# Kernel optimization log

Hardware: AMD Instinct MI355X
Metric: run time of the kernel (lower is better)

Reference implementation:

```python
"""Hybrid streaming-encoder trunk: 2 interleaved layers with post-LN DeepNorm residuals and Hymba-style meta tokens.

Layer i uses token mixer (i mod 2): layer 0 is a multi-scale causal pooling mixer (PoolFormer style), layer 1 is
forgetting attention (FoX). Each token mixer is followed by a dense SwiGLU FFN. Every sub-layer is applied as
h <- LayerNorm(alpha * h + sublayer(h)).

Inputs:
  x           (BATCH, SEQ, D_MODEL)                    frame features
  meta_tokens (N_META, D_MODEL)                        learned prefix tokens
  pool_w      (N_POOL_LAYERS, N_POOL_GROUPS, C, C)     per-group linear maps, C = D_MODEL / 4
  pool_scale  (N_POOL_LAYERS, D_MODEL)                 per-channel scale
  fox_w_in    (N_FOX_LAYERS, D_MODEL, 3*D_MODEL + N_HEADS)  single combined q/k/v/forget projection
  fox_b_f     (N_FOX_LAYERS, N_HEADS)                  forget-gate bias
  fox_w_o     (N_FOX_LAYERS, D_MODEL, D_MODEL)         attention output projection
  ffn_w_gate, ffn_w_up (DEPTH, D_MODEL, D_FF); ffn_w_down (DEPTH, D_FF, D_MODEL)
  ln_g, ln_b  (DEPTH, 2, D_MODEL)                      post-norm gains / biases (after mixer, after FFN)
Output: (BATCH, SEQ, D_MODEL); the meta-token positions are dropped.
"""
import jax, jax.numpy as jnp
from jax import lax

D_MODEL = 1024
BATCH = 8
SEQ = 4096
DEPTH = 2

CHUNK = 64
Q_BLOCK = 2 * CHUNK
N_META = 16
N_MIXERS = 2
POOL_WINDOWS = (2, 4, 8, 16)
N_POOL_GROUPS = len(POOL_WINDOWS)
POOL_GROUP = D_MODEL // N_POOL_GROUPS
MAX_WINDOW = max(POOL_WINDOWS)
N_HEADS = 16
HEAD_DIM = D_MODEL // N_HEADS
D_FF = -(-8 * D_MODEL // (3 * 256)) * 256
N_POOL_LAYERS = (DEPTH + 1) // 2
N_FOX_LAYERS = DEPTH // 2
DN_ALPHA = (2.0 * DEPTH) ** 0.25
DN_BETA = (8.0 * DEPTH) ** -0.25
LN_EPS = 1e-5


def layer_norm(x, g, b):
    xf = x.astype(jnp.float32)
    mu = jnp.mean(xf, axis=-1, keepdims=True)
    var = jnp.mean(jnp.square(xf - mu), axis=-1, keepdims=True)
    y = (xf - mu) * lax.rsqrt(var + LN_EPS)
    return (y * g.astype(jnp.float32) + b.astype(jnp.float32)).astype(x.dtype)


def pool_mixer(x, w_grp, scale):
    """Multi-scale trailing-mean pooling minus identity, per-group linear map, per-channel scale.
    x (B, L, D); w_grp (G, C, C); scale (D,)."""
    B, L, D = x.shape
    xf = x.astype(jnp.float32)
    P = jnp.pad(jnp.cumsum(xf, axis=1), ((0, 0), (MAX_WINDOW, 0), (0, 0)))
    t1 = jnp.arange(1, L + 1, dtype=jnp.float32)
    groups = []
    for g, w in enumerate(POOL_WINDOWS):
        sl = slice(g * POOL_GROUP, (g + 1) * POOL_GROUP)
        win_sum = P[:, MAX_WINDOW:MAX_WINDOW + L, sl] - P[:, MAX_WINDOW - w:MAX_WINDOW - w + L, sl]
        cnt = jnp.minimum(t1, float(w))[None, :, None]
        groups.append(win_sum / cnt - xf[:, :, sl])
    y = jnp.stack(groups, axis=2).astype(x.dtype)
    y = jnp.einsum('blgc,gce->blge', y, w_grp).reshape(B, L, D)
    return y * scale


def fox_mixer(x, w_in, b_f, w_o):
    """Forgetting attention: softmax(q k^T / sqrt(d) + c_t - c_s) with c = cumsum(log sigmoid(w_f x + b_f)),
    strictly causal per frame, swept over 128-query blocks. x (B, L, D)."""
    B, L, D = x.shape
    proj = jnp.einsum('bld,de->ble', x, w_in)
    q, k, v, f_logit = jnp.split(proj, [D, 2 * D, 3 * D], axis=-1)
    to_heads = lambda t: t.reshape(B, L, N_HEADS, HEAD_DIM).transpose(0, 2, 1, 3)
    q, k, v = to_heads(q), to_heads(k), to_heads(v)
    log_f = jax.nn.log_sigmoid((f_logit + b_f).astype(jnp.float32))
    c = jnp.cumsum(log_f, axis=1).transpose(0, 2, 1)
    Lp = -(-L // Q_BLOCK) * Q_BLOCK
    pad = Lp - L
    padl = lambda t: jnp.pad(t, ((0, 0), (0, 0), (0, pad), (0, 0)))
    q, k, v = padl(q), padl(k), padl(v)
    c = jnp.pad(c, ((0, 0), (0, 0), (0, pad)))
    scale = HEAD_DIM ** -0.5
    neg = jnp.finfo(jnp.float32).min
    outs = []
    for qb in range(Lp // Q_BLOCK):
        q0, q1 = qb * Q_BLOCK, (qb + 1) * Q_BLOCK
        s = jnp.einsum('bhqd,bhkd->bhqk', q[:, :, q0:q1], k[:, :, :q1],
                       preferred_element_type=jnp.float32) * scale
        s = s + c[:, :, q0:q1, None] - c[:, :, None, :q1]
        mask = jnp.arange(q0, q1)[:, None] >= jnp.arange(q1)[None, :]
        s = jnp.where(mask[None, None], s, neg)
        p = jax.nn.softmax(s, axis=-1).astype(v.dtype)
        outs.append(jnp.einsum('bhqk,bhkd->bhqd', p, v[:, :, :q1]))
    o = jnp.concatenate(outs, axis=2)[:, :, :L]
    o = o.transpose(0, 2, 1, 3).reshape(B, L, D)
    return jnp.einsum('bld,de->ble', o, w_o)


def swiglu(x, w_gate, w_up, w_down):
    hg = jnp.einsum('bld,df->blf', x, w_gate)
    hu = jnp.einsum('bld,df->blf', x, w_up)
    return jnp.einsum('blf,fd->bld', jax.nn.silu(hg) * hu, w_down)


def setup_inputs(seed: int = 0) -> dict:
    key = jax.random.key(seed)
    ks = jax.random.split(key, 16)
    nrm = lambda k, shp: jax.random.normal(k, shp, dtype=jnp.float32)
    D, H, C, F = D_MODEL, N_HEADS, POOL_GROUP, D_FF
    x = nrm(ks[0], (BATCH, SEQ, D))
    meta_tokens = nrm(ks[1], (N_META, D))
    pool_w = nrm(ks[2], (N_POOL_LAYERS, N_POOL_GROUPS, C, C)) * (C ** -0.5) * DN_BETA
    pool_scale = 1.0 + 0.02 * nrm(ks[3], (N_POOL_LAYERS, D))
    w_qk = nrm(ks[4], (N_FOX_LAYERS, D, 2 * D)) * (D ** -0.5)
    w_v = nrm(ks[5], (N_FOX_LAYERS, D, D)) * (D ** -0.5) * DN_BETA
    w_f = nrm(ks[6], (N_FOX_LAYERS, D, H)) * (D ** -0.5)
    fox_w_in = jnp.concatenate([w_qk, w_v, w_f], axis=-1)
    fox_b_f = 2.0 + 0.1 * nrm(ks[7], (N_FOX_LAYERS, H))
    fox_w_o = nrm(ks[8], (N_FOX_LAYERS, D, D)) * (D ** -0.5) * DN_BETA
    ffn_w_gate = nrm(ks[9], (DEPTH, D, F)) * (D ** -0.5) * DN_BETA
    ffn_w_up = nrm(ks[10], (DEPTH, D, F)) * (D ** -0.5) * DN_BETA
    ffn_w_down = nrm(ks[11], (DEPTH, F, D)) * (F ** -0.5) * DN_BETA
    ln_g = 1.0 + 0.02 * nrm(ks[12], (DEPTH, 2, D))
    ln_b = 0.02 * nrm(ks[13], (DEPTH, 2, D))
    return {"x": x, "meta_tokens": meta_tokens, "pool_w": pool_w, "pool_scale": pool_scale,
            "fox_w_in": fox_w_in, "fox_b_f": fox_b_f, "fox_w_o": fox_w_o,
            "ffn_w_gate": ffn_w_gate, "ffn_w_up": ffn_w_up, "ffn_w_down": ffn_w_down,
            "ln_g": ln_g, "ln_b": ln_b}


def reference(x, meta_tokens, pool_w, pool_scale, fox_w_in, fox_b_f, fox_w_o,
              ffn_w_gate, ffn_w_up, ffn_w_down, ln_g, ln_b):
    B = x.shape[0]
    meta = jnp.broadcast_to(meta_tokens[None].astype(x.dtype), (B, N_META, D_MODEL))
    h = jnp.concatenate([meta, x], axis=1)
    for i in range(DEPTH):
        j = i // N_MIXERS
        if i % N_MIXERS == 0:
            m = pool_mixer(h, pool_w[j], pool_scale[j])
        else:
            m = fox_mixer(h, fox_w_in[j], fox_b_f[j], fox_w_o[j])
        h = layer_norm(DN_ALPHA * h + m, ln_g[i, 0], ln_b[i, 0])
        f = swiglu(h, ffn_w_gate[i], ffn_w_up[i], ffn_w_down[i])
        h = layer_norm(DN_ALPHA * h + f, ln_g[i, 1], ln_b[i, 1])
    return h[:, N_META:]
```

## Files before the change

kernel.hip:

```cpp
#include <hip/hip_runtime.h>
#include <hip/hip_cooperative_groups.h>
#include <cstdio>
#include <cstdint>
namespace cg = cooperative_groups;

#define LAS __attribute__((address_space(3)))
typedef unsigned short bf16_t;
typedef short bf16x8 __attribute__((ext_vector_type(8)));
typedef short s16x4 __attribute__((ext_vector_type(4)));
typedef float f32x4 __attribute__((ext_vector_type(4)));
typedef float f32x2 __attribute__((ext_vector_type(2)));
typedef float f32x16 __attribute__((ext_vector_type(16)));
typedef unsigned u32x4 __attribute__((ext_vector_type(4)));
typedef unsigned u32x2 __attribute__((ext_vector_type(2)));
typedef __bf16 bf16x2_t __attribute__((ext_vector_type(2)));

constexpr int BATCH = 8, SEQ = 4096, NMETA = 16, LSEQ = SEQ + NMETA;
constexpr int D = 1024, DFF = 2816, NH = 16, HD = 64;
constexpr int M = BATCH * LSEQ;
constexpr int MP = 33024;
constexpr int LPAD = 4352, PADF = 240;
constexpr int MA = BATCH * LPAD;
constexpr int NIN = 3328;
constexpr float ALPHA = 1.41421356237309515f;
constexpr float LN_EPS = 1e-5f;
constexpr float LOG2E = 1.4426950408889634f;
constexpr float QSCALE = 0.125f * LOG2E;
constexpr float NEGBIG = -1e30f;

constexpr size_t MiB = 1u << 20;
constexpr size_t WS_CTL = 0;
constexpr size_t WS_WPOOL = 1 * MiB, WS_WGU0 = 2 * MiB, WS_WD0 = 13 * MiB, WS_WIN = 19 * MiB, WS_WO = 26 * MiB, WS_WGU1 = 28 * MiB, WS_WD1 = 39 * MiB;
constexpr size_t WS_H = 48 * MiB;
constexpr size_t WS_HB = 177 * MiB;
constexpr size_t WS_ACT = 242 * MiB;
constexpr size_t WS_Q = 242 * MiB, WS_K = 310 * MiB, WS_V = 378 * MiB;
constexpr size_t WS_LF = 446 * MiB;
constexpr size_t WS_C2 = 449 * MiB;
constexpr size_t WS_END = 452 * MiB;
static_assert(WS_H + (size_t)MP * D * 4 <= WS_HB && WS_HB + (size_t)MP * D * 2 <= WS_ACT && WS_ACT + (size_t)MP * DFF * 2 <= WS_LF, "ws map");
static_assert(WS_Q + (size_t)MA * D * 2 <= WS_K && WS_K + (size_t)MA * D * 2 <= WS_V && WS_V + (size_t)MA * D * 2 <= WS_LF, "ws map 2");
static_assert(WS_V - WS_K == WS_K - WS_Q && WS_LF + (size_t)M * 16 * 4 <= WS_C2 && WS_C2 + (size_t)128 * LPAD * 4 <= WS_END, "ws map 3");

constexpr int LDS_BYTES = 135168;
constexpr int LDSCTL_OFF = 131072;


__device__ __forceinline__ int lane_id_asm() { int l; asm volatile("v_mbcnt_lo_u32_b32 %0, -1, 0\n\tv_mbcnt_hi_u32_b32 %0, -1, %0" : "=v"(l)); return l; }
__device__ __forceinline__ void grid_bar(unsigned* ctr, unsigned target, int wave) {
    asm volatile("s_waitcnt vmcnt(0)" ::: "memory");
    __syncthreads();
    if (wave == 0 && lane_id_asm() == 0) {
        __builtin_amdgcn_fence(__ATOMIC_RELEASE, "agent");
        asm volatile("s_waitcnt vmcnt(0)" ::: "memory");
        __hip_atomic_fetch_add(ctr, 1u, __ATOMIC_RELAXED, __HIP_MEMORY_SCOPE_AGENT);
        while (__hip_atomic_load(ctr, __ATOMIC_RELAXED, __HIP_MEMORY_SCOPE_AGENT) < target) __builtin_amdgcn_s_sleep(2);
        __builtin_amdgcn_fence(__ATOMIC_ACQUIRE, "agent");
        asm volatile("s_waitcnt vmcnt(0)" ::: "memory");
    }
    __syncthreads();
}

namespace pg8 {
constexpr int BM = 256, BK = 64, HALF = 128, HTB = HALF * BK * 2, NXCD = 8, WGM = 8;
__host__ __device__ __forceinline__ int lds_byte(int r, int c) { const int st = (r >> 4) * 2 + (c >> 5), rr = r & 15, cc = c & 31, ob = rr * 64 + cc * 2; return st * 1024 + (ob ^ (((ob >> 9) & 1) << 5)); }
__host__ __device__ __forceinline__ void stage_rc(int b, int& R, int& C) { const int st = b / 1024, sb = b % 1024, swz = sb ^ (((sb >> 9) & 1) << 5); R = (st >> 1) * 16 + swz / 64; C = (st & 1) * 32 + (swz % 64) / 2; }
__host__ __device__ __forceinline__ int perm32(int rho) { const int n = rho >> 4, i = rho & 15; return 8 * (i >> 2) + 4 * n + (i & 3); }

struct Unit { int pm, pn; };
struct Gemm { const bf16_t* A; const bf16_t* Bt; int lda, ldb, K, a_pn_bytes; };

struct StaticOrder {
    int nM, nN, nwg, G, c;
    __device__ void init(int M_, int N_, int G_, int c_) { nM = M_ / BM; nN = N_ / BM; nwg = nM * nN; G = G_; c = c_; }
    __device__ bool next(int i, Unit& u) const {
        const long L = (long)i * G + c; if (L >= nwg) return false;
        int wgid = (int)L; { const int q = nwg / NXCD, r = nwg % NXCD, xcd = wgid % NXCD, off = wgid / NXCD; wgid = (xcd < r ? xcd * (q + 1) : r * (q + 1) + (xcd - r) * q) + off; }
        const int nig = WGM * nN, gid = wgid / nig, fm = gid * WGM, gsz = (nM - fm) < WGM ? (nM - fm) : WGM;
        u.pm = fm + ((wgid % nig) % gsz); u.pn = (wgid % nig) / gsz; return true;
    }
};

template <class Epi, class Sched, bool ALIGN_EPI>
__device__ __forceinline__ void gemm_phase(LAS unsigned char* lds, const Gemm g, const Sched& S, const Epi& E, const int wid) {
    const int lane = lane_id_asm(), tid = wid * 64 + lane;
    const int wr = wid >> 2, wc = wid & 3, fr = lane & 15, fq = lane >> 4;
    const int nt = g.K / BK;
    unsigned voffA[2], voffB[2];
#pragma unroll
    for (int i = 0; i < 2; ++i) { int R, C; stage_rc(tid * 16 + i * 8192, R, C); const int Rb = (R & ~31) + perm32(R & 31);
        voffA[i] = (unsigned)(R * g.lda + C) * 2u; voffB[i] = (unsigned)(Rb * g.ldb + C) * 2u; }
    const size_t kstep = (size_t)(BK * 2);
    const size_t hA = (size_t)HALF * g.lda * 2, hB = (size_t)HALF * g.ldb * 2, tA = 2 * hA, tB = 2 * hB;
    const unsigned ldsw = (unsigned)wid * 1024u;
    const int aoff = lds_byte(wr * 64 + fr, fq * 8), boff = lds_byte(wc * 32 + fr, fq * 8);
#define PG8_SA(b, h) (((b) * 2 + (h)) * HTB)
#define PG8_SB(b, h) ((4 + (b) * 2 + (h)) * HTB)
#define PG8_STAGE(bufoff, gbase, voff) do { _Pragma("unroll") for (int _i = 0; _i < 2; ++_i) \
        __builtin_amdgcn_global_load_lds((const unsigned*)((const char*)(gbase) + (voff)[_i]), (LAS unsigned*)(lds + (bufoff) + ldsw + _i * 8192), 16, 0, 0); } while (0)
#define PG8_LDA(dst, b, h) do { _Pragma("unroll") for (int m = 0; m < 4; ++m) _Pragma("unroll") for (int k = 0; k < 2; ++k) dst[m][k] = *(const LAS bf16x8*)(lds + PG8_SA(b, h) + aoff + m * 2048 + k * 1024); } while (0)
#define PG8_LDB(dst, b, h) do { _Pragma("unroll") for (int n = 0; n < 2; ++n) _Pragma("unroll") for (int k = 0; k < 2; ++k) dst[n][k] = *(const LAS bf16x8*)(lds + PG8_SB(b, h) + boff + n * 2048 + k * 1024); } while (0)
#define PG8_MMA(ai, bj, At, Bt) do { __builtin_amdgcn_s_setprio(1); _Pragma("unroll") for (int m = 0; m < 4; ++m) _Pragma("unroll") for (int n = 0; n < 2; ++n) _Pragma("unroll") for (int k = 0; k < 2; ++k) \
        acc[ai][bj][m][n] = __builtin_amdgcn_mfma_f32_16x16x32_bf16(Bt[n][k], At[m][k], acc[ai][bj][m][n], 0, 0, 0); __builtin_amdgcn_s_setprio(0); } while (0)
#define PG8_WAIT_V(n) asm volatile("s_waitcnt vmcnt(" #n ")" ::: "memory")
#define PG8_WAIT_L(n) asm volatile("s_waitcnt lgkmcnt(" #n ")" ::: "memory")
#define PG8_BAR __builtin_amdgcn_s_barrier()
#define PG8_SCHED __builtin_amdgcn_sched_barrier(0)
    Unit cur, nxt; int ui = 0;
    if (!S.next(0, cur)) return;
    f32x4 acc[2][2][4][2];
#pragma unroll
    for (int a = 0; a < 2; ++a)
#pragma unroll
        for (int b = 0; b < 2; ++b)
#pragma unroll
            for (int m = 0; m < 4; ++m)
#pragma unroll
                for (int n = 0; n < 2; ++n) acc[a][b][m][n] = (f32x4){0.f, 0.f, 0.f, 0.f};
    bf16x8 At[4][2], B0[2][2], B1[2][2];
    const char* cA = (const char*)g.A + (size_t)cur.pm * tA + (size_t)cur.pn * g.a_pn_bytes; const char* cB = (const char*)g.Bt + (size_t)cur.pn * tB;
    PG8_STAGE(PG8_SB(0, 0), cB, voffB); PG8_STAGE(PG8_SB(0, 1), cB + hB, voffB); PG8_STAGE(PG8_SA(0, 0), cA, voffA); PG8_STAGE(PG8_SA(0, 1), cA + hA, voffA);
    if (wr == 1) PG8_BAR;
    PG8_WAIT_V(2); PG8_BAR;
    PG8_STAGE(PG8_SB(1, 0), cB + kstep, voffB); PG8_STAGE(PG8_SA(1, 0), cA + kstep, voffA); PG8_STAGE(PG8_SB(1, 1), cB + hB + kstep, voffB);
    PG8_WAIT_V(6); PG8_BAR;
    for (;;) {
        const bool has_next = S.next(ui + 1, nxt);
        const char* nA = has_next ? (const char*)g.A + (size_t)nxt.pm * tA + (size_t)nxt.pn * g.a_pn_bytes : cA; const char* nB = has_next ? (const char*)g.Bt + (size_t)nxt.pn * tB : cB;
        for (int t = 0; t < nt; t += 2) {
            const bool last = (t == nt - 2);
            const char* a1 = cA + (size_t)(t + 1) * kstep;
            const char* a2 = last ? nA : cA + (size_t)(t + 2) * kstep; const char* b2 = last ? nB : cB + (size_t)(t + 2) * kstep;
            const char* a3 = a2 + kstep; const char* b3 = b2 + kstep;
            PG8_LDB(B0, 0, 0); PG8_LDB(B1, 0, 1); PG8_SCHED; PG8_LDA(At, 0, 0); PG8_STAGE(PG8_SA(1, 1), a1 + hA, voffA);
            PG8_WAIT_V(8); PG8_WAIT_L(0); PG8_BAR; PG8_MMA(0, 0, At, B0); PG8_MMA(0, 1, At, B1); PG8_BAR; PG8_SCHED;
            PG8_LDA(At, 0, 1); PG8_STAGE(PG8_SB(0, 0), b2, voffB); PG8_STAGE(PG8_SB(0, 1), b2 + hB, voffB); PG8_STAGE(PG8_SA(0, 0), a2, voffA);
            PG8_WAIT_V(8); PG8_WAIT_L(0); PG8_BAR; PG8_MMA(1, 0, At, B0); PG8_MMA(1, 1, At, B1); PG8_BAR; PG8_SCHED;
            PG8_LDB(B0, 1, 0); PG8_LDB(B1, 1, 1); PG8_SCHED; PG8_LDA(At, 1, 0); PG8_STAGE(PG8_SA(0, 1), a2 + hA, voffA);
            PG8_WAIT_V(8); PG8_WAIT_L(0); PG8_BAR; PG8_MMA(0, 0, At, B0); PG8_MMA(0, 1, At, B1); PG8_BAR; PG8_SCHED;
            PG8_LDA(At, 1, 1); PG8_STAGE(PG8_SB(1, 0), b3, voffB); PG8_STAGE(PG8_SB(1, 1), b3 + hB, voffB); PG8_STAGE(PG8_SA(1, 0), a3, voffA);
            PG8_WAIT_V(8); PG8_WAIT_L(0); PG8_BAR; PG8_MMA(1, 0, At, B0); PG8_MMA(1, 1, At, B1); PG8_BAR; PG8_SCHED;
        }
        if constexpr (ALIGN_EPI) { if (wr == 0) PG8_BAR; }
        E(acc, cur, wr, wc, fr, fq);
        if (!has_next) break;
#pragma unroll
        for (int a = 0; a < 2; ++a)
#pragma unroll
            for (int b = 0; b < 2; ++b)
#pragma unroll
                for (int m = 0; m < 4; ++m)
#pragma unroll
                    for (int n = 0; n < 2; ++n) acc[a][b][m][n] = (f32x4){0.f, 0.f, 0.f, 0.f};
        cur = nxt; cA = nA; cB = nB; ++ui;
        if constexpr (ALIGN_EPI) { if (wr == 1) PG8_BAR; }
    }
    PG8_WAIT_V(0);
    if constexpr (!ALIGN_EPI) { if (wr == 0) PG8_BAR; }
    PG8_BAR;
#undef PG8_SA
#undef PG8_SB
#undef PG8_STAGE
#undef PG8_LDA
#undef PG8_LDB
#undef PG8_MMA
#undef PG8_WAIT_V
#undef PG8_WAIT_L
#undef PG8_BAR
#undef PG8_SCHED
}

__device__ __forceinline__ unsigned cvt_pk_bf16(float lo, float hi) { f32x2 v = {lo, hi}; bf16x2_t b = __builtin_convertvector(v, bf16x2_t); return __builtin_bit_cast(unsigned, b); }
__device__ __forceinline__ float silu_f(float x) { return x * __builtin_amdgcn_rcpf(1.0f + __builtin_amdgcn_exp2f(-LOG2E * x)); }

struct EpiSwiGLU {
    bf16_t* O;
    __device__ __forceinline__ void operator()(const f32x4 (&acc)[2][2][4][2], const Unit& u, int wr, int wc, int fr, int fq) const {
        const int row0 = u.pm * BM + wr * 64 + fr, col0 = u.pn * 128 + wc * 32 + 8 * fq;
#pragma unroll
        for (int ai = 0; ai < 2; ++ai)
#pragma unroll
            for (int m = 0; m < 4; ++m) {
                bf16_t* rowp = O + (size_t)(row0 + ai * HALF + m * 16) * DFF + col0;
                const f32x4 g0 = acc[ai][0][m][0], g1 = acc[ai][0][m][1], u0 = acc[ai][1][m][0], u1 = acc[ai][1][m][1];
                u32x4 w;
                w.x = cvt_pk_bf16(silu_f(g0[0]) * u0[0], silu_f(g0[1]) * u0[1]); w.y = cvt_pk_bf16(silu_f(g0[2]) * u0[2], silu_f(g0[3]) * u0[3]);
                w.z = cvt_pk_bf16(silu_f(g1[0]) * u1[0], silu_f(g1[1]) * u1[1]); w.w = cvt_pk_bf16(silu_f(g1[2]) * u1[2], silu_f(g1[3]) * u1[3]);
                *(u32x4*)rowp = w;
                asm volatile("" ::: "memory");
            }
    }
};
struct EpiResid {
    float* H;
    __device__ __forceinline__ void operator()(const f32x4 (&acc)[2][2][4][2], const Unit& u, int wr, int wc, int fr, int fq) const {
        const int row0 = u.pm * BM + wr * 64 + fr, col0 = u.pn * BM + wc * 32 + 8 * fq;
#pragma unroll
        for (int ai = 0; ai < 2; ++ai)
#pragma unroll
            for (int m = 0; m < 4; ++m) {
                const int row = row0 + ai * HALF + m * 16;
                if (row < M) {
                    float* rowp = H + (size_t)row * D + col0;
#pragma unroll
                    for (int bj = 0; bj < 2; ++bj)
#pragma unroll
                        for (int n = 0; n < 2; ++n) { f32x4* p = (f32x4*)(rowp + bj * HALF + 4 * n); const f32x4 v = *p; *p = v * ALPHA + acc[ai][bj][m][n]; }
                }
            }
    }
};
struct EpiOutProj {
    float* H;
    __device__ __forceinline__ void operator()(const f32x4 (&acc)[2][2][4][2], const Unit& u, int wr, int wc, int fr, int fq) const {
        const int b = u.pm / 17; const int minrow = (u.pm - b * 17 == 0) ? PADF : 0;
        const int lrow0 = wr * 64 + fr, col0 = u.pn * BM + wc * 32 + 8 * fq;
        float* base = H + ((size_t)(u.pm * BM) - (size_t)(PADF * (b + 1))) * D + col0;
#pragma unroll
        for (int ai = 0; ai < 2; ++ai)
#pragma unroll
            for (int m = 0; m < 4; ++m) {
                const int lrow = lrow0 + ai * HALF + m * 16;
                if (lrow >= minrow) {
                    float* rowp = base + (size_t)lrow * D;
#pragma unroll
                    for (int bj = 0; bj < 2; ++bj)
#pragma unroll
                        for (int n = 0; n < 2; ++n) { f32x4* p = (f32x4*)(rowp + bj * HALF + 4 * n); const f32x4 v = *p; *p = v * ALPHA + acc[ai][bj][m][n]; }
                }
                asm volatile("" ::: "memory");
            }
    }
};
struct EpiPool {
    const float* x; const float* meta; const float* scale; float* H;
    __device__ __forceinline__ void operator()(const f32x4 (&acc)[2][2][4][2], const Unit& u, int wr, int wc, int fr, int fq) const {
        const int row0 = u.pm * BM + wr * 64 + fr, col0 = u.pn * BM + wc * 32 + 8 * fq;
        const int blo = (u.pm * BM) / LSEQ, bound = (blo + 1) * LSEQ;
#pragma unroll
        for (int ai = 0; ai < 2; ++ai)
#pragma unroll
            for (int m = 0; m < 4; ++m) {
                const int row = row0 + ai * HALF + m * 16;
                if (row < M) {
                    const int b = blo + (row >= bound ? 1 : 0), p = row - b * LSEQ;
                    const float* src = (p < NMETA ? meta + (size_t)p * D : x + (size_t)(row - NMETA * (b + 1)) * D) + col0;
                    float* rowp = H + (size_t)row * D + col0;
#pragma unroll
                    for (int bj = 0; bj < 2; ++bj)
#pragma unroll
                        for (int n = 0; n < 2; ++n) { const f32x4 v = *(const f32x4*)(src + bj * HALF + 4 * n); const f32x4 sc = *(const f32x4*)(scale + col0 + bj * HALF + 4 * n);
                            *(f32x4*)(rowp + bj * HALF + 4 * n) = v * ALPHA + acc[ai][bj][m][n] * sc; }
                }
                asm volatile("" ::: "memory");
            }
    }
};
struct EpiQKV {
    bf16_t* QKV; float* LF;
    __device__ __forceinline__ void operator()(const f32x4 (&acc)[2][2][4][2], const Unit& u, int wr, int wc, int fr, int fq) const {
        const int row0 = u.pm * BM + wr * 64 + fr; const int t = u.pn >> 2;
        const int blo = (u.pm * BM) / LSEQ, bound = (blo + 1) * LSEQ;
        if (t < 3) {
            bf16_t* base = QKV + (size_t)t * ((WS_K - WS_Q) / 2); const float sc = (t == 0) ? QSCALE : 1.0f;
            const int col0 = (u.pn & 3) * BM + wc * 32 + 8 * fq;
#pragma unroll
            for (int ai = 0; ai < 2; ++ai)
#pragma unroll
                for (int m = 0; m < 4; ++m) {
                    const int row = row0 + ai * HALF + m * 16;
                    if (row < M) {
                        const int prow = row + PADF * (blo + 1) + (row >= bound ? PADF : 0);
                        bf16_t* rowp = base + (size_t)prow * D + col0;
#pragma unroll
                        for (int bj = 0; bj < 2; ++bj) { const f32x4 v0 = acc[ai][bj][m][0] * sc, v1 = acc[ai][bj][m][1] * sc;
                            u32x4 w; w.x = cvt_pk_bf16(v0[0], v0[1]); w.y = cvt_pk_bf16(v0[2], v0[3]); w.z = cvt_pk_bf16(v1[0], v1[1]); w.w = cvt_pk_bf16(v1[2], v1[3]);
                            *(u32x4*)(rowp + bj * HALF) = w; }
                    }
                    asm volatile("" ::: "memory");
                }
        } else if (wc == 0 && fq < 2) {
#pragma unroll
            for (int ai = 0; ai < 2; ++ai)
#pragma unroll
                for (int m = 0; m < 4; ++m) {
                    const int row = row0 + ai * HALF + m * 16;
                    if (row < M) {
#pragma unroll
                        for (int n = 0; n < 2; ++n) *(f32x4*)(LF + (size_t)row * 16 + 8 * fq + 4 * n) = acc[ai][0][m][n];
                    }
                }
        }
    }
};
}

__device__ __forceinline__ float wave_sum(float v) {
#pragma unroll
    for (int o = 1; o < 64; o <<= 1) v += __shfl_xor(v, o);
    return v;
}
__device__ __forceinline__ unsigned pk2(float lo, float hi) { return pg8::cvt_pk_bf16(lo, hi); }

__device__ __forceinline__ void transpose_item(const float* W, int ldw, int k0, int n0, int n_valid, bf16_t* WT, int ldwt, int dst_row0, LAS float* scr, int lane) {
#pragma unroll 8
    for (int i = 0; i < 32; ++i) { const int kk = 2 * i + (lane >> 5); const int n = n0 + (lane & 31); scr[kk * 33 + (lane & 31)] = (n < n_valid) ? W[(size_t)(k0 + kk) * ldw + n] : 0.f; }
    asm volatile("s_waitcnt lgkmcnt(0)" ::: "memory");
    const int c = lane & 7;
#pragma unroll
    for (int j = 0; j < 4; ++j) { const int n = (lane >> 3) + 8 * j; const LAS float* s = scr + (8 * c) * 33 + n;
        u32x4 o; o.x = pk2(s[0 * 33], s[1 * 33]); o.y = pk2(s[2 * 33], s[3 * 33]); o.z = pk2(s[4 * 33], s[5 * 33]); o.w = pk2(s[6 * 33], s[7 * 33]);
        *(u32x4*)(WT + (size_t)(dst_row0 + n) * ldwt + k0 + 8 * c) = o; }
    asm volatile("s_waitcnt lgkmcnt(0)" ::: "memory");
}

struct Args {
    const float* x; const float* meta; const float* pool_w; const float* pool_scale; const float* w_in; const float* b_f; const float* w_o;
    const float* w_gate; const float* w_up; const float* w_down; const float* ln_g; const float* ln_b;
    float* out; unsigned char* ws;
};

__device__ __forceinline__ void phase_prologue(const Args& a, LAS unsigned char* lds, int gw, int NGW, int wave, int lane) {
    unsigned char* ws = a.ws;
    LAS float* scr = (LAS float*)(lds + wave * 16384);
    constexpr int I_POOL = 4 * 4 * 8;
    constexpr int I_GU = 16 * 88;
    constexpr int I_DN = 44 * 32;
    constexpr int I_IN = 16 * 104;
    constexpr int I_O = 16 * 32;
    constexpr int NITEMS = I_POOL + 4 * I_GU + 2 * I_DN + I_IN + I_O;
    for (int it = gw; it < NITEMS; it += NGW) {
        int r = it;
        if (r < I_POOL) { const int g = r / 32, rr = r % 32, kb = rr / 8, nb = rr % 8;
            transpose_item(a.pool_w + (size_t)g * 65536, 256, 64 * kb, 32 * nb, 256, (bf16_t*)(ws + WS_WPOOL), 256, g * 256 + 32 * nb, scr, lane); continue; }
        r -= I_POOL;
        if (r < 4 * I_GU) { const int which = r / I_GU, rr = r % I_GU, layer = which >> 1, up = which & 1, kb = rr / 88, nb = rr % 88, n0 = 32 * nb;
            const float* W = (up ? a.w_up : a.w_gate) + (size_t)layer * D * DFF;
            bf16_t* WT = (bf16_t*)(ws + (layer ? WS_WGU1 : WS_WGU0));
            transpose_item(W, DFF, 64 * kb, n0, DFF, WT, D, (n0 / 128) * 256 + up * 128 + (n0 % 128), scr, lane); continue; }
        r -= 4 * I_GU;
        if (r < 2 * I_DN) { const int layer = r / I_DN, rr = r % I_DN, kb = rr / 32, nb = rr % 32;
            transpose_item(a.w_down + (size_t)layer * DFF * D, D, 64 * kb, 32 * nb, D, (bf16_t*)(ws + (layer ? WS_WD1 : WS_WD0)), DFF, 32 * nb, scr, lane); continue; }
        r -= 2 * I_DN;
        if (r < I_IN) { const int kb = r / 104, nb = r % 104;
            transpose_item(a.w_in, 3 * D + NH, 64 * kb, 32 * nb, 3 * D + NH, (bf16_t*)(ws + WS_WIN), D, 32 * nb, scr, lane); continue; }
        r -= I_IN;
        { const int kb = r / 32, nb = r % 32; transpose_item(a.w_o, D, 64 * kb, 32 * nb, D, (bf16_t*)(ws + WS_WO), D, 32 * nb, scr, lane); }
    }
    bf16_t* Y = (bf16_t*)(ws + WS_ACT);
    constexpr int CH_PER_B = LSEQ / 16;
    for (int ck = gw; ck < BATCH * CH_PER_B; ck += NGW) {
        const int b = ck / CH_PER_B, r0 = (ck % CH_PER_B) * 16;
        f32x4 S[4];
#pragma unroll
        for (int g = 0; g < 4; ++g) S[g] = (f32x4){0.f, 0.f, 0.f, 0.f};
#define H0ROW(p) (((p) < NMETA) ? a.meta + (size_t)(p) * D : a.x + ((size_t)b * SEQ + ((p) - NMETA)) * D)
#pragma unroll
        for (int g = 0; g < 4; ++g) { const int w = 2 << g;
            for (int s = r0 - w + 1; s < r0; ++s) if (s >= 0) S[g] += *(const f32x4*)(H0ROW(s) + g * 256 + lane * 4); }
        for (int p = r0; p < r0 + 16; ++p) {
            const float* cur = H0ROW(p);
#pragma unroll
            for (int g = 0; g < 4; ++g) { const int w = 2 << g;
                const f32x4 xv = *(const f32x4*)(cur + g * 256 + lane * 4);
                S[g] += xv;
                const int cnt = (p + 1 < w) ? (p + 1) : w;
                const f32x4 y = S[g] * (1.0f / (float)cnt) - xv;
                u32x2 o; o.x = pk2(y[0], y[1]); o.y = pk2(y[2], y[3]);
                *(u32x2*)(Y + (size_t)(b * LSEQ + p) * D + g * 256 + lane * 4) = o;
                const int sub = p - w + 1;
                if (sub >= 0) S[g] -= *(const f32x4*)(H0ROW(sub) + g * 256 + lane * 4);
            }
        }
#undef H0ROW
    }
}

template <bool FINAL>
__device__ __forceinline__ void phase_ln(const Args& a, const float* g, const float* bta, int gw, int NGW, int lane) {
    float* H = (float*)(a.ws + WS_H); bf16_t* HB = (bf16_t*)(a.ws + WS_HB);
    f32x4 gv[4], bv[4];
#pragma unroll
    for (int j = 0; j < 4; ++j) { gv[j] = *((const f32x4*)g + lane + 64 * j); bv[j] = *((const f32x4*)bta + lane + 64 * j); }
    for (int m = gw; m < M; m += NGW) {
        f32x4* xr = (f32x4*)(H + (size_t)m * D) + lane;
        f32x4 v[4]; float s = 0.f;
#pragma unroll
        for (int j = 0; j < 4; ++j) { v[j] = xr[64 * j]; s += (v[j].x + v[j].y) + (v[j].z + v[j].w); }
        const float mean = wave_sum(s) * (1.f / D); float s2 = 0.f;
#pragma unroll
        for (int j = 0; j < 4; ++j) { v[j] = v[j] - mean; s2 += (v[j].x * v[j].x + v[j].y * v[j].y) + (v[j].z * v[j].z + v[j].w * v[j].w); }
        const float rstd = 1.f / sqrtf(wave_sum(s2) * (1.f / D) + LN_EPS);
        if (FINAL) {
            const int b = m / LSEQ, p = m - b * LSEQ;
            if (p >= NMETA) { f32x4* o = (f32x4*)(a.out + ((size_t)b * SEQ + (p - NMETA)) * D) + lane;
#pragma unroll
                for (int j = 0; j < 4; ++j) o[64 * j] = v[j] * rstd * gv[j] + bv[j]; }
        } else {
            u32x2* o8 = (u32x2*)(HB + (size_t)m * D) + lane;
#pragma unroll
            for (int j = 0; j < 4; ++j) { const f32x4 y = v[j] * rstd * gv[j] + bv[j]; xr[64 * j] = y; u32x2 w; w.x = pk2(y.x, y.y); w.y = pk2(y.z, y.w); o8[64 * j] = w; }
        }
    }
}

__device__ __forceinline__ float log2_sigmoid(float xx) { return -LOG2E * (fmaxf(-xx, 0.f) + log1pf(__expf(-fabsf(xx)))); }
__device__ __forceinline__ void phase_cumsum(const Args& a, int gw, int NGW, int lane) {
    const float* LF = (const float*)(a.ws + WS_LF); float* C2 = (float*)(a.ws + WS_C2);
    for (int bh = gw; bh < BATCH * NH; bh += NGW) {
        const int b = bh >> 4, h = bh & 15;
        const float bias = a.b_f[h];
        const int p0 = lane * 65; const int p1 = (p0 + 65 < LSEQ) ? p0 + 65 : LSEQ;
        float sum = 0.f;
        for (int p = p0; p < p1; ++p) sum += log2_sigmoid(LF[(size_t)(b * LSEQ + p) * 16 + h] + bias);
        float incl = sum;
#pragma unroll
        for (int off = 1; off < 64; off <<= 1) { const float t = __shfl_up(incl, off); if (lane >= off) incl += t; }
        float run = incl - sum;
        for (int p = p0; p < p1; ++p) { run += log2_sigmoid(LF[(size_t)(b * LSEQ + p) * 16 + h] + bias); C2[(size_t)bh * LPAD + PADF + p] = run; }
        for (int i = lane; i < PADF; i += 64) C2[(size_t)bh * LPAD + i] = 0.f;
    }
    for (int r = gw; r < 3 * BATCH * PADF; r += NGW) {
        const int t = r / (BATCH * PADF), rr = r % (BATCH * PADF), b = rr / PADF, pp = rr % PADF;
        bf16_t* base = (bf16_t*)(a.ws + (t == 0 ? WS_Q : t == 1 ? WS_K : WS_V)) + (size_t)(b * LPAD + pp) * D;
        u32x4 z = {0u, 0u, 0u, 0u};
        *((u32x4*)base + lane) = z; *((u32x4*)base + 64 + lane) = z;
    }
}

namespace att {
constexpr int RSK = 144, RSV = 192, KBUF = 64 * RSK, VBUF = 64 * RSV;
constexpr int OFF_K = 0, OFF_V = 2 * KBUF, OFF_C = OFF_V + 2 * VBUF, OFF_W = OFF_C + 2 * 256, TOTAL = OFF_W + 8 * 256;
static_assert(TOTAL <= 131072, "attention LDS");
constexpr int NQB = LPAD / 256;
constexpr int NUNITS = BATCH * NH * NQB;
__device__ __forceinline__ int crow(int r, int hi) { return (r & 3) + 8 * (r >> 2) + 4 * hi; }

__device__ __forceinline__ void attn_unit(int bh, int qb, const bf16_t* Q, const bf16_t* K, const bf16_t* V, bf16_t* O, const float* C2, LAS unsigned char* lds, const int wid) {
    const int lane = lane_id_asm(), tid = wid * 64 + lane, r32 = lane & 31, hi = lane >> 5;
    const int b = bh >> 4, h = bh & 15;
    const size_t rowbase = (size_t)b * LPAD;
    const int qw0 = qb * 256 + wid * 32, myq = qw0 + r32;
    bf16x8 qr[4];
    { const bf16_t* Qp = Q + (rowbase + myq) * D + h * HD;
#pragma unroll
      for (int d0 = 0; d0 < 4; ++d0) qr[d0] = *(const bf16x8*)(Qp + d0 * 16 + hi * 8); }
    const float cq = C2[(size_t)bh * LPAD + myq];
    float m_run = NEGBIG, l_run = 0.f;
    f32x16 o[2];
#pragma unroll
    for (int r = 0; r < 16; ++r) { o[0][r] = 0.f; o[1][r] = 0.f; }
    const int thi = 4 * qb + 3;
    const int srow = tid >> 3, sch = tid & 7;
    const bf16_t* gK = K + (rowbase + srow) * D + h * HD + sch * 8;
    const bf16_t* gV = V + (rowbase + srow) * D + h * HD + sch * 8;
    const float* gC = C2 + (size_t)bh * LPAD;
    LAS float* wsf = (LAS float*)(lds + OFF_W) + wid * 64;
    { const u32x4 kv = *(const u32x4*)(gK + (size_t)thi * 64 * D), vv = *(const u32x4*)(gV + (size_t)thi * 64 * D);
      *(LAS u32x4*)(lds + OFF_K + srow * RSK + sch * 16) = kv; *(LAS u32x4*)(lds + OFF_V + srow * RSV + sch * 16) = vv;
      if (tid < 64) *(LAS float*)(lds + OFF_C + tid * 4) = gC[thi * 64 + tid]; }
    __syncthreads();
    const int i16 = lane & 15, q4 = i16 >> 2, p4 = i16 & 3, blk = (lane >> 4) & 1;
    const int vtr_off = (4 * hi + q4) * RSV + (16 * blk + 4 * p4) * 2;
    int it = 0;
    for (int t = thi; t >= 3; --t, ++it) {
        const int buf = it & 1;
        u32x4 kvn = {0u, 0u, 0u, 0u}, vvn = {0u, 0u, 0u, 0u}; float cn = 0.f;
        if (t > 3) { kvn = *(const u32x4*)(gK + (size_t)(t - 1) * 64 * D); vvn = *(const u32x4*)(gV + (size_t)(t - 1) * 64 * D); if (tid < 64) cn = gC[(t - 1) * 64 + tid]; }
        const int k0 = t * 64;
        if (k0 <= qw0 + 31) {
            const LAS unsigned char* Kb = lds + OFF_K + buf * KBUF; const LAS unsigned char* Vb = lds + OFF_V + buf * VBUF;
            const LAS float* ckp = (const LAS float*)(lds + OFF_C + buf * 256);
            f32x16 p0, p1;
#pragma unroll
            for (int r = 0; r < 16; ++r) { p0[r] = 0.f; p1[r] = 0.f; }
#pragma unroll
            for (int d0 = 0; d0 < 4; ++d0) {
                const bf16x8 a0 = *(const LAS bf16x8*)(Kb + r32 * RSK + (d0 * 16 + hi * 8) * 2);
                const bf16x8 a1 = *(const LAS bf16x8*)(Kb + (32 + r32) * RSK + (d0 * 16 + hi * 8) * 2);
                p0 = __builtin_amdgcn_mfma_f32_32x32x16_bf16(a0, qr[d0], p0, 0, 0, 0);
                p1 = __builtin_amdgcn_mfma_f32_32x32x16_bf16(a1, qr[d0], p1, 0, 0, 0);
            }
#pragma unroll
            for (int g = 0; g < 4; ++g) {
                const f32x4 c0 = *(const LAS f32x4*)(ckp + 8 * g + 4 * hi), c1 = *(const LAS f32x4*)(ckp + 32 + 8 * g + 4 * hi);
#pragma unroll
                for (int j = 0; j < 4; ++j) { p0[4 * g + j] += cq - c0[j]; p1[4 * g + j] += cq - c1[j]; }
            }
            if (t == 3 || k0 + 63 > qw0) {
#pragma unroll
                for (int r = 0; r < 16; ++r) { const int kv = k0 + crow(r, hi);
                    if (kv > myq || kv < PADF) p0[r] = NEGBIG;
                    if (kv + 32 > myq || kv + 32 < PADF) p1[r] = NEGBIG; }
            }
            float mx = fmaxf(p0[0], p1[0]);
#pragma unroll
            for (int r = 1; r < 16; ++r) mx = fmaxf(mx, fmaxf(p0[r], p1[r]));
            mx = fmaxf(mx, __shfl_xor(mx, 32));
            const float m_new = fmaxf(m_run, mx);
            if (__any(m_new > m_run)) {
                const float alpha = __builtin_amdgcn_exp2f(m_run - m_new);
                l_run *= alpha;
                if (hi == 0) wsf[r32] = alpha;
                asm volatile("s_waitcnt lgkmcnt(0)" ::: "memory");
#pragma unroll
                for (int g = 0; g < 4; ++g) { const f32x4 f = *(const LAS f32x4*)(wsf + 8 * g + 4 * hi);
#pragma unroll
                    for (int j = 0; j < 4; ++j) { o[0][4 * g + j] *= f[j]; o[1][4 * g + j] *= f[j]; } }
                asm volatile("s_waitcnt lgkmcnt(0)" ::: "memory");
                m_run = m_new;
            }
            float ls = 0.f;
#pragma unroll
            for (int r = 0; r < 16; ++r) { p0[r] = __builtin_amdgcn_exp2f(p0[r] - m_run); p1[r] = __builtin_amdgcn_exp2f(p1[r] - m_run); ls += p0[r] + p1[r]; }
            l_run += ls;
            bf16x8 pa[4];
#pragma unroll
            for (int s = 0; s < 4; ++s) { u32x4 w;
#pragma unroll
                for (int j = 0; j < 4; ++j) { const int r = 8 * (s & 1) + 2 * j; w[j] = (s < 2) ? pg8::cvt_pk_bf16(p0[r], p0[r + 1]) : pg8::cvt_pk_bf16(p1[r], p1[r + 1]); }
                pa[s] = __builtin_bit_cast(bf16x8, w); }
#pragma unroll
            for (int d0 = 0; d0 < 2; ++d0)
#pragma unroll
                for (int s = 0; s < 4; ++s) {
                    const LAS unsigned char* vp = Vb + vtr_off + (16 * s) * RSV + d0 * 64;
                    const s16x4 lo = __builtin_bit_cast(s16x4, __builtin_amdgcn_ds_read_tr16_b64_v4i16((LAS s16x4*)vp));
                    const s16x4 hh = __builtin_bit_cast(s16x4, __builtin_amdgcn_ds_read_tr16_b64_v4i16((LAS s16x4*)(vp + 8 * RSV)));
                    const bf16x8 vb = __builtin_shufflevector(lo, hh, 0, 1, 2, 3, 4, 5, 6, 7);
                    o[d0] = __builtin_amdgcn_mfma_f32_32x32x16_bf16(pa[s], vb, o[d0], 0, 0, 0);
                }
        }
        if (t > 3) {
            const int nb = buf ^ 1;
            *(LAS u32x4*)(lds + OFF_K + nb * KBUF + srow * RSK + sch * 16) = kvn; *(LAS u32x4*)(lds + OFF_V + nb * VBUF + srow * RSV + sch * 16) = vvn;
            if (tid < 64) *(LAS float*)(lds + OFF_C + nb * 256 + tid * 4) = cn;
        }
        __syncthreads();
    }
    float l_tot = l_run + __shfl_xor(l_run, 32);
    if (hi == 0) wsf[r32] = 1.0f / l_tot;
    asm volatile("s_waitcnt lgkmcnt(0)" ::: "memory");
    bf16_t* Op = O + (rowbase + qw0) * D + h * HD + r32;
#pragma unroll
    for (int g = 0; g < 4; ++g) { const f32x4 f = *(const LAS f32x4*)(wsf + 8 * g + 4 * hi);
#pragma unroll
        for (int j = 0; j < 4; ++j) { const int r = 4 * g + j; const int qrow = crow(r, hi);
            const unsigned w0 = pg8::cvt_pk_bf16(o[0][r] * f[j], 0.f), w1 = pg8::cvt_pk_bf16(o[1][r] * f[j], 0.f);
            Op[(size_t)qrow * D] = (bf16_t)(w0 & 0xffffu); Op[(size_t)qrow * D + 32] = (bf16_t)(w1 & 0xffffu); } }
    asm volatile("s_waitcnt lgkmcnt(0)" ::: "memory");
    __syncthreads();
}
}

__global__ void __launch_bounds__(512, 2) fwd_megakernel(Args a) {
    extern __shared__ __attribute__((aligned(16))) unsigned char lds_raw[];
    LAS unsigned char* lds = (LAS unsigned char*)lds_raw;
    const int wave = __builtin_amdgcn_readfirstlane(threadIdx.x >> 6);
    const int G = gridDim.x, bx = blockIdx.x;
    const int vcu = (G % 8 == 0) ? (bx % 8) * (G / 8) + bx / 8 : bx;
    const int gw = vcu * 8 + wave, NGW = G * 8;
    unsigned char* ws = a.ws;
    float* H = (float*)(ws + WS_H); bf16_t* HB = (bf16_t*)(ws + WS_HB); bf16_t* ACT = (bf16_t*)(ws + WS_ACT);
    unsigned* barctr = (unsigned*)(ws + WS_CTL) + 64; unsigned nbar = 0;
#define LANE() lane_id_asm()
#define GSYNC() do { ++nbar; grid_bar(barctr, nbar * (unsigned)G, wave); } while (0)

    phase_prologue(a, lds, gw, NGW, wave, LANE());
    cg::this_grid().sync();
    { pg8::Gemm g{ACT, (const bf16_t*)(ws + WS_WPOOL), D, 256, 256, 512}; pg8::StaticOrder S; S.init(MP, D, G, bx);
      pg8::EpiPool E{a.x, a.meta, a.pool_scale, H};
      pg8::gemm_phase<pg8::EpiPool, pg8::StaticOrder, true>(lds, g, S, E, wave); }
    GSYNC();
    phase_ln<false>(a, a.ln_g, a.ln_b, gw, NGW, LANE());
    GSYNC();
#define FFN_PHASES(layer) do { \
        { pg8::Gemm g{HB, (const bf16_t*)(ws + ((layer) ? WS_WGU1 : WS_WGU0)), D, D, D, 0}; pg8::StaticOrder S; S.init(MP, 2 * DFF, G, bx); \
          pg8::EpiSwiGLU E{ACT}; \
          pg8::gemm_phase<pg8::EpiSwiGLU, pg8::StaticOrder, true>(lds, g, S, E, wave); } \
        GSYNC(); \
        { pg8::Gemm g{ACT, (const bf16_t*)(ws + ((layer) ? WS_WD1 : WS_WD0)), DFF, DFF, DFF, 0}; pg8::StaticOrder S; S.init(MP, D, G, bx); \
          pg8::EpiResid E{H}; \
          pg8::gemm_phase<pg8::EpiResid, pg8::StaticOrder, true>(lds, g, S, E, wave); } \
        GSYNC(); } while (0)
    FFN_PHASES(0);
    phase_ln<false>(a, a.ln_g + D, a.ln_b + D, gw, NGW, LANE());
    GSYNC();
    { pg8::Gemm g{HB, (const bf16_t*)(ws + WS_WIN), D, D, D, 0}; pg8::StaticOrder S; S.init(MP, NIN, G, bx);
      pg8::EpiQKV E{(bf16_t*)(ws + WS_Q), (float*)(ws + WS_LF)};
      pg8::gemm_phase<pg8::EpiQKV, pg8::StaticOrder, true>(lds, g, S, E, wave); }
    GSYNC();
    phase_cumsum(a, gw, NGW, LANE());
    GSYNC();
    { unsigned* ctr = (unsigned*)(ws + WS_CTL); LAS unsigned* sh = (LAS unsigned*)(lds + LDSCTL_OFF);
      for (;;) {
          if (wave == 0 && LANE() == 0) sh[0] = atomicAdd(ctr, 1u);
          __syncthreads();
          const unsigned idx = sh[0];
          __syncthreads();
          if (idx >= (unsigned)att::NUNITS) break;
          const int qb = att::NQB - 1 - (int)(idx / (BATCH * NH)), bh = (int)(idx % (BATCH * NH));
          att::attn_unit(bh, qb, (const bf16_t*)(ws + WS_Q), (const bf16_t*)(ws + WS_K), (const bf16_t*)(ws + WS_V), (bf16_t*)(ws + WS_Q), (const float*)(ws + WS_C2), lds, wave);
      } }
    GSYNC();
    { pg8::Gemm g{(const bf16_t*)(ws + WS_Q), (const bf16_t*)(ws + WS_WO), D, D, D, 0}; pg8::StaticOrder S; S.init(MA, D, G, bx);
      pg8::EpiOutProj E{H};
      pg8::gemm_phase<pg8::EpiOutProj, pg8::StaticOrder, true>(lds, g, S, E, wave); }
    GSYNC();
    phase_ln<false>(a, a.ln_g + 2 * D, a.ln_b + 2 * D, gw, NGW, LANE());
    GSYNC();
    FFN_PHASES(1);
    phase_ln<true>(a, a.ln_g + 3 * D, a.ln_b + 3 * D, gw, NGW, LANE());
}

extern "C" void kernel_launch(void* const* d_in, const int* in_sizes, int n_in, void* d_out, int out_size, void* d_ws, size_t ws_size, hipStream_t stream) {
    static int grid = 0;
    if (grid == 0) {
        if (n_in != 12 || ws_size < WS_END) { fprintf(stderr, "kernel_launch: unexpected n_in %d / ws_size %zu\n", n_in, ws_size); grid = -1; return; }
        int dev = 0, cus = 0, per_cu = 0;
        hipGetDevice(&dev);
        hipDeviceGetAttribute(&cus, hipDeviceAttributeMultiprocessorCount, dev);
        hipFuncSetAttribute((const void*)fwd_megakernel, hipFuncAttributeMaxDynamicSharedMemorySize, LDS_BYTES);
        hipOccupancyMaxActiveBlocksPerMultiprocessor(&per_cu, (const void*)fwd_megakernel, 512, LDS_BYTES);
        if (per_cu < 1) { fprintf(stderr, "kernel_launch: occupancy query says %d blocks per CU\n", per_cu); grid = -1; return; }
        grid = cus;
    }
    if (grid < 0) return;
    hipMemsetAsync((char*)d_ws + WS_CTL, 0, 4096, stream);
    Args a{};
    a.x = (const float*)d_in[0]; a.meta = (const float*)d_in[1]; a.pool_w = (const float*)d_in[2]; a.pool_scale = (const float*)d_in[3];
    a.w_in = (const float*)d_in[4]; a.b_f = (const float*)d_in[5]; a.w_o = (const float*)d_in[6];
    a.w_gate = (const float*)d_in[7]; a.w_up = (const float*)d_in[8]; a.w_down = (const float*)d_in[9]; a.ln_g = (const float*)d_in[10]; a.ln_b = (const float*)d_in[11];
    a.out = (float*)d_out; a.ws = (unsigned char*)d_ws;
    void* args[] = {&a};
    hipError_t e = hipLaunchCooperativeKernel((const void*)fwd_megakernel, dim3(grid), dim3(512), args, LDS_BYTES, stream);
    if (e != hipSuccess) fprintf(stderr, "cooperative launch failed: %s (grid %d)\n", hipGetErrorString(e), grid);
}
```

Before: 2.922 ms.

## Skip FoX attention key blocks whose forget-decay makes contributions negligible

Computes per-(batch,head) max key norm after the cumulative forget-gate sum, then in each attention unit bounds q·k by the max query norm times the max key norm and finds the oldest key block whose decay still matters. Blocks older than that bound are skipped, cutting attention work for heads with strong forgetting. Attention output moves to a separate buffer so Q is no longer overwritten, since Q is now read after other units may have written output. This adds an extra pass over K, atomics, and a barrier per unit, and the skip threshold is a heuristic bound that may drop small but nonzero contributions. It also adds a REP_ATT repetition macro for timing.

```diff
diff --git a/kernel.hip b/kernel.hip
--- a/kernel.hip
+++ b/kernel.hip
@@ -31,14 +31,15 @@
 constexpr size_t MiB = 1u << 20;
 constexpr size_t WS_CTL = 0;
 constexpr size_t WS_WPOOL = 1 * MiB, WS_WGU0 = 2 * MiB, WS_WD0 = 13 * MiB, WS_WIN = 19 * MiB, WS_WO = 26 * MiB, WS_WGU1 = 28 * MiB, WS_WD1 = 39 * MiB;
-constexpr size_t WS_H = 48 * MiB;
-constexpr size_t WS_HB = 177 * MiB;
+constexpr size_t WS_H = 45 * MiB;
+constexpr size_t WS_HB = 174 * MiB;
+constexpr size_t WS_O = WS_HB;
 constexpr size_t WS_ACT = 242 * MiB;
 constexpr size_t WS_Q = 242 * MiB, WS_K = 310 * MiB, WS_V = 378 * MiB;
 constexpr size_t WS_LF = 446 * MiB;
 constexpr size_t WS_C2 = 449 * MiB;
 constexpr size_t WS_END = 452 * MiB;
-static_assert(WS_H + (size_t)MP * D * 4 <= WS_HB && WS_HB + (size_t)MP * D * 2 <= WS_ACT && WS_ACT + (size_t)MP * DFF * 2 <= WS_LF, "ws map");
+static_assert(WS_WD1 + (size_t)D * DFF * 2 <= WS_H && WS_O + (size_t)MA * D * 2 <= WS_ACT && WS_H + (size_t)MP * D * 4 <= WS_HB && WS_HB + (size_t)MP * D * 2 <= WS_ACT && WS_ACT + (size_t)MP * DFF * 2 <= WS_LF, "ws map");
 static_assert(WS_Q + (size_t)MA * D * 2 <= WS_K && WS_K + (size_t)MA * D * 2 <= WS_V && WS_V + (size_t)MA * D * 2 <= WS_LF, "ws map 2");
 static_assert(WS_V - WS_K == WS_K - WS_Q && WS_LF + (size_t)M * 16 * 4 <= WS_C2 && WS_C2 + (size_t)128 * LPAD * 4 <= WS_END, "ws map 3");
 
@@ -420,6 +421,19 @@
         for (int p = p0; p < p1; ++p) { run += log2_sigmoid(LF[(size_t)(b * LSEQ + p) * 16 + h] + bias); C2[(size_t)bh * LPAD + PADF + p] = run; }
         for (int i = lane; i < PADF; i += 64) C2[(size_t)bh * LPAD + i] = 0.f;
     }
+    { unsigned* KMAX = (unsigned*)(a.ws + WS_CTL) + 256; const bf16_t* Kb = (const bf16_t*)(a.ws + WS_K);
+      for (int it = gw; it < BATCH * NH * 65; it += NGW) {
+          const int bh = it / 65, t = 3 + it % 65, b = bh >> 4, h = bh & 15; const int pp = t * 64 + lane;
+          float n2 = 0.f;
+          if (pp >= PADF) { const u32x4* kp = (const u32x4*)(Kb + ((size_t)b * LPAD + pp) * D + h * HD);
+#pragma unroll
+              for (int c = 0; c < 8; ++c) { const u32x4 w = kp[c];
+#pragma unroll
+                  for (int j = 0; j < 4; ++j) { const float lo = __uint_as_float(w[j] << 16), hi = __uint_as_float(w[j] & 0xffff0000u); n2 += lo * lo + hi * hi; } } }
+#pragma unroll
+          for (int o = 1; o < 64; o <<= 1) n2 = fmaxf(n2, __shfl_xor(n2, o));
+          if (lane == 0) atomicMax(KMAX + bh, __float_as_uint(sqrtf(n2)));
+      } }
     for (int r = gw; r < 3 * BATCH * PADF; r += NGW) {
         const int t = r / (BATCH * PADF), rr = r % (BATCH * PADF), b = rr / PADF, pp = rr % PADF;
         bf16_t* base = (bf16_t*)(a.ws + (t == 0 ? WS_Q : t == 1 ? WS_K : WS_V)) + (size_t)(b * LPAD + pp) * D;
@@ -436,7 +450,7 @@
 constexpr int NUNITS = BATCH * NH * NQB;
 __device__ __forceinline__ int crow(int r, int hi) { return (r & 3) + 8 * (r >> 2) + 4 * hi; }
 
-__device__ __forceinline__ void attn_unit(int bh, int qb, const bf16_t* Q, const bf16_t* K, const bf16_t* V, bf16_t* O, const float* C2, LAS unsigned char* lds, const int wid) {
+__device__ __forceinline__ void attn_unit(int bh, int qb, const bf16_t* Q, const bf16_t* K, const bf16_t* V, bf16_t* O, const float* C2, const unsigned* KMAXp, LAS unsigned char* lds, const int wid) {
     const int lane = lane_id_asm(), tid = wid * 64 + lane, r32 = lane & 31, hi = lane >> 5;
     const int b = bh >> 4, h = bh & 15;
     const size_t rowbase = (size_t)b * LPAD;
@@ -451,6 +465,29 @@
 #pragma unroll
     for (int r = 0; r < 16; ++r) { o[0][r] = 0.f; o[1][r] = 0.f; }
     const int thi = 4 * qb + 3;
+    int t_lo;
+    { float qn2 = 0.f;
+#pragma unroll
+      for (int d0 = 0; d0 < 4; ++d0)
+#pragma unroll
+          for (int j = 0; j < 8; ++j) { const float v = __uint_as_float(((unsigned)(unsigned short)qr[d0][j]) << 16); qn2 += v * v; }
+      qn2 += __shfl_xor(qn2, 32);
+#pragma unroll
+      for (int o = 1; o < 32; o <<= 1) qn2 = fmaxf(qn2, __shfl_xor(qn2, o));
+      LAS float* qsh = (LAS float*)(lds + OFF_W);
+      if (lane == 0) qsh[wid * 64] = qn2;
+      __syncthreads();
+      float qm = qsh[0];
+#pragma unroll
+      for (int w = 1; w < 8; ++w) qm = fmaxf(qm, qsh[w * 64]);
+      const float kmax = __uint_as_float(((const unsigned*)KMAXp)[bh]);
+      const float X = C2[(size_t)bh * LPAD + qb * 256] + 2.02f * sqrtf(qm) * kmax + 152.0f;
+      int cand = thi;
+      for (int t = 3 + lane; t <= thi; t += 64) if (C2[(size_t)bh * LPAD + t * 64 + 63] <= X) cand = min(cand, t);
+#pragma unroll
+      for (int o = 1; o < 64; o <<= 1) cand = min(cand, __shfl_xor(cand, o));
+      t_lo = __builtin_amdgcn_readfirstlane(cand);
+      __syncthreads(); }
     const int srow = tid >> 3, sch = tid & 7;
     const bf16_t* gK = K + (rowbase + srow) * D + h * HD + sch * 8;
     const bf16_t* gV = V + (rowbase + srow) * D + h * HD + sch * 8;
@@ -463,10 +500,10 @@
     const int i16 = lane & 15, q4 = i16 >> 2, p4 = i16 & 3, blk = (lane >> 4) & 1;
     const int vtr_off = (4 * hi + q4) * RSV + (16 * blk + 4 * p4) * 2;
     int it = 0;
-    for (int t = thi; t >= 3; --t, ++it) {
+    for (int t = thi; t >= t_lo; --t, ++it) {
         const int buf = it & 1;
         u32x4 kvn = {0u, 0u, 0u, 0u}, vvn = {0u, 0u, 0u, 0u}; float cn = 0.f;
-        if (t > 3) { kvn = *(const u32x4*)(gK + (size_t)(t - 1) * 64 * D); vvn = *(const u32x4*)(gV + (size_t)(t - 1) * 64 * D); if (tid < 64) cn = gC[(t - 1) * 64 + tid]; }
+        if (t > t_lo) { kvn = *(const u32x4*)(gK + (size_t)(t - 1) * 64 * D); vvn = *(const u32x4*)(gV + (size_t)(t - 1) * 64 * D); if (tid < 64) cn = gC[(t - 1) * 64 + tid]; }
         const int k0 = t * 64;
         if (k0 <= qw0 + 31) {
             const LAS unsigned char* Kb = lds + OFF_K + buf * KBUF; const LAS unsigned char* Vb = lds + OFF_V + buf * VBUF;
@@ -531,7 +568,7 @@
                     o[d0] = __builtin_amdgcn_mfma_f32_32x32x16_bf16(pa[s], vb, o[d0], 0, 0, 0);
                 }
         }
-        if (t > 3) {
+        if (t > t_lo) {
             const int nb = buf ^ 1;
             *(LAS u32x4*)(lds + OFF_K + nb * KBUF + srow * RSK + sch * 16) = kvn; *(LAS u32x4*)(lds + OFF_V + nb * VBUF + srow * RSV + sch * 16) = vvn;
             if (tid < 64) *(LAS float*)(lds + OFF_C + nb * 256 + tid * 4) = cn;
@@ -592,7 +629,10 @@
     GSYNC();
     phase_cumsum(a, gw, NGW, LANE());
     GSYNC();
-    { unsigned* ctr = (unsigned*)(ws + WS_CTL); LAS unsigned* sh = (LAS unsigned*)(lds + LDSCTL_OFF);
+#ifndef REP_ATT
+#define REP_ATT 1
+#endif
+    for (int rep = 0; rep < REP_ATT; ++rep) { unsigned* ctr = (unsigned*)(ws + WS_CTL) + 128 * rep; LAS unsigned* sh = (LAS unsigned*)(lds + LDSCTL_OFF);
       for (;;) {
           if (wave == 0 && LANE() == 0) sh[0] = atomicAdd(ctr, 1u);
           __syncthreads();
@@ -600,10 +640,10 @@
           __syncthreads();
           if (idx >= (unsigned)att::NUNITS) break;
           const int qb = att::NQB - 1 - (int)(idx / (BATCH * NH)), bh = (int)(idx % (BATCH * NH));
-          att::attn_unit(bh, qb, (const bf16_t*)(ws + WS_Q), (const bf16_t*)(ws + WS_K), (const bf16_t*)(ws + WS_V), (bf16_t*)(ws + WS_Q), (const float*)(ws + WS_C2), lds, wave);
+          att::attn_unit(bh, qb, (const bf16_t*)(ws + WS_Q), (const bf16_t*)(ws + WS_K), (const bf16_t*)(ws + WS_V), (bf16_t*)(ws + WS_O), (const float*)(ws + WS_C2), (const unsigned*)(ws + WS_CTL) + 256, lds, wave);
       } }
     GSYNC();
-    { pg8::Gemm g{(const bf16_t*)(ws + WS_Q), (const bf16_t*)(ws + WS_WO), D, D, D, 0}; pg8::StaticOrder S; S.init(MA, D, G, bx);
+    { pg8::Gemm g{(const bf16_t*)(ws + WS_O), (const bf16_t*)(ws + WS_WO), D, D, D, 0}; pg8::StaticOrder S; S.init(MA, D, G, bx);
       pg8::EpiOutProj E{H};
       pg8::gemm_phase<pg8::EpiOutProj, pg8::StaticOrder, true>(lds, g, S, E, wave); }
     GSYNC();
```

Result: faster. 2.529 ms (-13.4%).
